# Optimization experiments

Measured on AMD Instinct MI355X. Metric: run time of the kernel, lower is better.

The kernel has to match this reference:

```python
"""Hybrid bidirectional diffusion / flow-matching backbone over latent tokens with a context prefix.

Inputs:
  x      (BATCH, SEQ, D_MODEL)      noisy latent tokens, flattened grid, row = t // GRID_W, col = t % GRID_W
  c      (BATCH, D_MODEL)           per-sample conditioning (timestep + pooled condition)
  ctx    (BATCH, CTX_LEN, D_MODEL)  context tokens (un-noised prefix, no positions)
  c_ctx  (D_MODEL,)                 learned modulation vector for context tokens
  plus per-layer parameters (stacked per mixer type).
Layer i uses mixer (i mod 3): 0 = Fourier token mixing, 1 = bidirectional mLSTM, 2 = grouped-query
attention with 2-D axial rotary positions. Each layer: RMSNorm -> adaLN shift/scale -> mixer branch
(gated by SiLU path) -> out projection -> adaLN-gated residual add. Output: final RMSNorm of the
latent stream, shape (BATCH, SEQ, D_MODEL).
"""
import functools
import jax, jax.numpy as jnp
from jax import lax

D_MODEL = 2048
BATCH = 16
SEQ = 2048
DEPTH = 4

GRID_W = 64
CTX_LEN = 256
N_MIXERS = 3
EPS = 1e-6

F_GROUPS = 4
M_HEADS = 8
M_DQK = D_MODEL // (2 * M_HEADS)
M_DV = D_MODEL // M_HEADS
M_QK = M_HEADS * M_DQK
M_V = M_HEADS * M_DV
M_CHUNK = 64
M_IN = 2 * M_QK + 3 * M_V + 4 * M_HEADS
A_HEADS = 16
A_KV = 4
A_HD = 128
A_GROUP = A_HEADS // A_KV
A_Q = A_HEADS * A_HD
A_KVW = A_KV * A_HD
A_IN = 2 * A_Q + 2 * A_KVW
A_BLOCK = 128
A_ROT_AXIS = A_HD // 2
ROPE_THETA = 10000.0

N_FNET = (DEPTH + 2) // 3
N_MLSTM = (DEPTH + 1) // 3
N_ATTN = DEPTH // 3


def _rmsnorm(x, g):
    x32 = x.astype(jnp.float32)
    y = x32 * lax.rsqrt(jnp.mean(x32 * x32, axis=-1, keepdims=True) + EPS)
    return (y * g.astype(jnp.float32)).astype(x.dtype)


def _fourier_mix(h):
    B, T, D = h.shape
    hg = h.astype(jnp.float32).reshape(B, T, F_GROUPS, D // F_GROUPS)
    y = jnp.fft.fft2(hg, axes=(1, 3), norm='ortho').real
    return y.reshape(B, T, D).astype(h.dtype)


def _fnet_branch(h, w_gate, w_out):
    return (_fourier_mix(h) * jax.nn.silu(h @ w_gate)) @ w_out


def _mlstm_chunk(carry, xs, emit):
    C, n, m = carry
    q, k, v, ig, lf = xs
    L = lf.shape[-1]
    b = jnp.cumsum(lf, axis=-1)
    b_end = b[..., -1]
    g = b_end[..., None] - b + ig
    m_new = jnp.maximum(b_end + m, jnp.max(g, axis=-1))
    w = jnp.exp(g - m_new[..., None])
    decay = jnp.exp(b_end + m - m_new)
    C_new = decay[..., None, None] * C + jnp.einsum('bhsd,bhse->bhde', k * w[..., None], v)
    n_new = decay[..., None] * n + jnp.einsum('bhs,bhsd->bhd', w, k)
    if not emit:
        return (C_new, n_new, m_new), None
    order = jnp.tril(jnp.ones((L, L), dtype=bool))
    dmat = jnp.where(order, b[..., :, None] - b[..., None, :] + ig[..., None, :], -jnp.inf)
    inter = b + m[..., None]
    m_t = jnp.maximum(inter, jnp.max(dmat, axis=-1))
    s = jnp.einsum('bhtd,bhsd->bhts', q, k) * jnp.exp(dmat - m_t[..., None])
    a = jnp.exp(inter - m_t)
    num = a[..., None] * jnp.einsum('bhtd,bhde->bhte', q, C) + jnp.einsum('bhts,bhse->bhte', s, v)
    den = a * jnp.einsum('bhtd,bhd->bht', q, n) + jnp.sum(s, axis=-1)
    h = num / jnp.maximum(jnp.abs(den), jnp.exp(-m_t))[..., None]
    return (C_new, n_new, m_new), h


def _mlstm_scan(q, k, v, ig, lf, state, emit):
    B, NH, T, _ = q.shape
    nc = T // M_CHUNK

    def to_chunks(a):
        a = a.reshape(a.shape[:2] + (nc, M_CHUNK) + a.shape[3:])
        return jnp.moveaxis(a, 2, 0)

    xs = (to_chunks(q), to_chunks(k), to_chunks(v), to_chunks(ig), to_chunks(lf))
    state, h = lax.scan(functools.partial(_mlstm_chunk, emit=emit), state, xs)
    if emit:
        h = jnp.moveaxis(h, 0, 2).reshape(B, NH, T, M_DV)
    return state, h


def _mlstm_bidir(q, k, v, ig_f, lf_f, ig_b, lf_b, st_f, st_b, emit):
    st_f, h_f = _mlstm_scan(q, k, v, ig_f, lf_f, st_f, emit)
    flip = lambda a: jnp.flip(a, axis=2)
    st_b, h_b = _mlstm_scan(flip(q), flip(k), flip(v), flip(ig_b), flip(lf_b), st_b, emit)
    h = (h_f + flip(h_b)) if emit else None
    return st_f, st_b, h


def _mlstm_branch(h_lat, h_ctx, w_in, b_gate, hn, w_out, ctx_out):
    f32 = jnp.float32
    idx = [M_QK, 2 * M_QK, 2 * M_QK + M_V, 2 * M_QK + 2 * M_V, 2 * M_QK + 2 * M_V + 4 * M_HEADS]

    def project(h):
        B, T, _ = h.shape
        q, k, v, o, g, z = jnp.split(h @ w_in, idx, axis=-1)
        heads = lambda a, d: a.reshape(B, T, M_HEADS, d).transpose(0, 2, 1, 3).astype(f32)
        q = heads(q, M_DQK) * (M_DQK ** -0.5)
        k = heads(k, M_DQK)
        v = heads(v, M_DV)
        g = (g.astype(f32) + b_gate.astype(f32)).reshape(B, T, 4, M_HEADS).transpose(2, 0, 3, 1)
        ig_f, fg_f, ig_b, fg_b = g[0], g[1], g[2], g[3]
        scan_in = (q, k, v, ig_f, jax.nn.log_sigmoid(fg_f), ig_b, jax.nn.log_sigmoid(fg_b))
        return scan_in, o, z

    def finish(h, o, z):
        B, _, T, _ = h.shape
        h = h.transpose(0, 2, 1, 3)
        y = jax.nn.sigmoid(o.astype(f32)).reshape(B, T, M_HEADS, M_DV) * h
        y = _rmsnorm(y, hn.reshape(M_HEADS, M_DV)).reshape(B, T, M_V).astype(z.dtype)
        return (y * jax.nn.silu(z)) @ w_out

    B = h_ctx.shape[0]
    zero = (jnp.zeros((B, M_HEADS, M_DQK, M_DV), f32), jnp.zeros((B, M_HEADS, M_DQK), f32),
            jnp.zeros((B, M_HEADS), f32))
    ctx_in, o_c, z_c = project(h_ctx)
    st_f, st_b, h_c = _mlstm_bidir(*ctx_in, zero, zero, emit=ctx_out)
    lat_in, o_x, z_x = project(h_lat)
    _, _, h_x = _mlstm_bidir(*lat_in, st_f, st_b, emit=True)
    y_lat = finish(h_x, o_x, z_x)
    y_ctx = finish(h_c, o_c, z_c) if ctx_out else None
    return y_lat, y_ctx


def _rope_tables(T):
    rows = T // GRID_W
    r = jnp.repeat(jnp.arange(rows), GRID_W).astype(jnp.float32)
    col = jnp.tile(jnp.arange(GRID_W), rows).astype(jnp.float32)
    freqs = ROPE_THETA ** (-jnp.arange(0, A_ROT_AXIS, 2, dtype=jnp.float32) / A_ROT_AXIS)
    ang = jnp.concatenate([r[:, None] * freqs, col[:, None] * freqs], axis=-1)
    return jnp.cos(ang), jnp.sin(ang)


def _rope(x, cos, sin):
    x32 = x.astype(jnp.float32).reshape(x.shape[:-1] + (A_HD // 2, 2))
    x0, x1 = x32[..., 0], x32[..., 1]
    c = cos[None, :, None, :]
    s = sin[None, :, None, :]
    out = jnp.stack([x0 * c - x1 * s, x0 * s + x1 * c], axis=-1).reshape(x.shape)
    return out.astype(x.dtype)


def _attend(q, k, v):
    B, Tq = q.shape[:2]
    nb = Tq // A_BLOCK
    qb = jnp.moveaxis(q.reshape((B, nb, A_BLOCK) + q.shape[2:]), 1, 0)

    def one(qblk):
        s = jnp.einsum('bqkgd,bskd->bkgqs', qblk, k).astype(jnp.float32) * (A_HD ** -0.5)
        p = jax.nn.softmax(s, axis=-1).astype(v.dtype)
        return jnp.einsum('bkgqs,bskd->bqkgd', p, v)

    o = lax.map(one, qb)
    return jnp.moveaxis(o, 0, 1).reshape(B, Tq, A_Q)


def _attn_branch(h_lat, h_ctx, w_in, qn, kn, w_out, ctx_out):
    def project(h):
        B, T, _ = h.shape
        q, k, v, z = jnp.split(h @ w_in, [A_Q, A_Q + A_KVW, A_Q + 2 * A_KVW], axis=-1)
        q = _rmsnorm(q.reshape(B, T, A_HEADS, A_HD), qn)
        k = _rmsnorm(k.reshape(B, T, A_KV, A_HD), kn)
        v = v.reshape(B, T, A_KV, A_HD)
        return q, k, v, z

    group = lambda q: q.reshape(q.shape[:2] + (A_KV, A_GROUP, A_HD))
    qc, kc, vc, zc = project(h_ctx)
    qx, kx, vx, zx = project(h_lat)
    cos, sin = _rope_tables(h_lat.shape[1])
    qx = _rope(qx, cos, sin)
    kx = _rope(kx, cos, sin)
    k_all = jnp.concatenate([kx, kc], axis=1)
    v_all = jnp.concatenate([vx, vc], axis=1)
    y_lat = (_attend(group(qx), k_all, v_all) * jax.nn.silu(zx)) @ w_out
    y_ctx = ((_attend(group(qc), kc, vc) * jax.nn.silu(zc)) @ w_out) if ctx_out else None
    return y_lat, y_ctx


def setup_inputs(seed: int = 0) -> dict:
    key = jax.random.key(seed)
    ks = jax.random.split(key, 20)
    D = D_MODEL
    nrm = lambda k, shape, s: jax.random.normal(k, shape, jnp.float32) * s
    f_bias = jnp.linspace(3.0, 6.0, M_HEADS, dtype=jnp.float32)
    base = jnp.stack([jnp.zeros_like(f_bias), f_bias, jnp.zeros_like(f_bias), f_bias])
    b_gate = (base[None] + nrm(ks[11], (N_MLSTM, 4, M_HEADS), 0.1)).reshape(N_MLSTM, 4 * M_HEADS)
    return {
        'x': nrm(ks[0], (BATCH, SEQ, D), 1.0),
        'c': nrm(ks[1], (BATCH, D), 1.0),
        'ctx': nrm(ks[2], (BATCH, CTX_LEN, D), 1.0),
        'c_ctx': nrm(ks[3], (D,), 1.0),
        'ada_w': nrm(ks[4], (DEPTH, D, 3 * D), 0.5 * D ** -0.5),
        'ada_b': nrm(ks[5], (DEPTH, 3 * D), 0.01),
        'norm_g': 1.0 + nrm(ks[6], (DEPTH, D), 0.02),
        'fnet_w_gate': nrm(ks[7], (N_FNET, D, D), D ** -0.5),
        'fnet_w_out': nrm(ks[8], (N_FNET, D, D), D ** -0.5),
        'mlstm_w_in': nrm(ks[9], (N_MLSTM, D, M_IN), D ** -0.5),
        'mlstm_b_gate': b_gate,
        'mlstm_hn': 1.0 + nrm(ks[12], (N_MLSTM, M_V), 0.02),
        'mlstm_w_out': nrm(ks[13], (N_MLSTM, M_V, D), M_V ** -0.5),
        'attn_w_in': nrm(ks[14], (N_ATTN, D, A_IN), D ** -0.5),
        'attn_qn': 1.0 + nrm(ks[15], (N_ATTN, A_HD), 0.02),
        'attn_kn': 1.0 + nrm(ks[16], (N_ATTN, A_HD), 0.02),
        'attn_w_out': nrm(ks[17], (N_ATTN, A_Q, D), A_Q ** -0.5),
        'final_g': 1.0 + nrm(ks[18], (D,), 0.02),
    }


def reference(x, c, ctx, c_ctx, ada_w, ada_b, norm_g, fnet_w_gate, fnet_w_out, mlstm_w_in,
              mlstm_b_gate, mlstm_hn, mlstm_w_out, attn_w_in, attn_qn, attn_kn, attn_w_out, final_g):
    sc = jax.nn.silu(c)
    sc_ctx = jax.nn.silu(c_ctx)
    for i in range(DEPTH):
        kind = i % N_MIXERS
        j = i // N_MIXERS
        ctx_out = i != DEPTH - 1
        shift, scale, gate = jnp.split(sc @ ada_w[i] + ada_b[i], 3, axis=-1)
        hx = _rmsnorm(x, norm_g[i]) * (1.0 + scale[:, None]) + shift[:, None]
        hc = None
        if ctx_out or kind != 0:
            shift_c, scale_c, gate_c = jnp.split(sc_ctx @ ada_w[i] + ada_b[i], 3, axis=-1)
            hc = _rmsnorm(ctx, norm_g[i]) * (1.0 + scale_c) + shift_c
        if kind == 0:
            y_x = _fnet_branch(hx, fnet_w_gate[j], fnet_w_out[j])
            y_c = _fnet_branch(hc, fnet_w_gate[j], fnet_w_out[j]) if ctx_out else None
        elif kind == 1:
            y_x, y_c = _mlstm_branch(hx, hc, mlstm_w_in[j], mlstm_b_gate[j], mlstm_hn[j],
                                     mlstm_w_out[j], ctx_out)
        else:
            y_x, y_c = _attn_branch(hx, hc, attn_w_in[j], attn_qn[j], attn_kn[j],
                                    attn_w_out[j], ctx_out)
        x = x + gate[:, None] * y_x
        if ctx_out:
            ctx = ctx + gate_c * y_c
    return _rmsnorm(x, final_g)
```

## Files before the change

kernel.hip:

```cpp
#include <hip/hip_runtime.h>
#include <hip/hip_cooperative_groups.h>
#include <cstdio>
#include <cstdint>
namespace cg = cooperative_groups;

#define LAS __attribute__((address_space(3)))
#define DI __device__ __forceinline__
typedef unsigned short bf16_t;
typedef short bf16x8 __attribute__((ext_vector_type(8)));
typedef short s16x4 __attribute__((ext_vector_type(4)));
typedef float f32x2 __attribute__((ext_vector_type(2)));
typedef float f32x4 __attribute__((ext_vector_type(4)));
typedef float f32x16 __attribute__((ext_vector_type(16)));
typedef unsigned u32x2 __attribute__((ext_vector_type(2)));
typedef unsigned u32x4 __attribute__((ext_vector_type(4)));
typedef __bf16 bf16v2 __attribute__((ext_vector_type(2)));

constexpr int DM = 2048, NB = 16, TL = 2048, TC = 256, TB = TL + TC, NTOK = NB * TB;
constexpr int NWAVES = 8, NTHREADS = 512;
constexpr float EPS = 1e-6f;
constexpr int MOD_LD = 3 * DM;
constexpr int M_WA_ROWS = 6400, M_WB_ROWS = 3072;
constexpr size_t MiB = 1u << 20;
constexpr size_t WS_MOD = 0;
constexpr size_t MOD_BYTES = (size_t)4 * 17 * MOD_LD * 4;
constexpr size_t WS_BAR = 1792 * 1024, ZERO_BYTES = 2 * MiB;
constexpr size_t WS_WFG = 2 * MiB, WS_WFO = 18 * MiB, WS_WMA = 34 * MiB, WS_WMB = 59 * MiB, WS_WMO = 71 * MiB, WS_WAI = 79 * MiB, WS_WAO = 99 * MiB;
constexpr size_t WS_DC = 107 * MiB, WS_DT = 108 * MiB, WS_DT2 = 124 * MiB, WS_CTXS = 125 * MiB, WS_H = 157 * MiB, WS_SCR = 301 * MiB;
constexpr size_t WS_END = 1024 * MiB;
constexpr size_t F_G = 0, F_PQX = 144 * MiB, F_PQC = 400 * MiB, F_A1 = 432 * MiB, F_NYQ = 496 * MiB;
constexpr size_t M_Q = 0, M_K = 72 * MiB, M_KVT = 144 * MiB, M_G32 = 360 * MiB, M_HF = 365 * MiB, M_HB = 509 * MiB, M_SO = 0, M_SZ = 144 * MiB;
constexpr size_t A_Q = 0, A_K = 144 * MiB, A_V = 180 * MiB, A_SZ = 216 * MiB;
static_assert(WS_SCR + M_HB + 144 * MiB <= WS_END, "ws map");
constexpr int LDS_BYTES = 147456 + 1024;

DI unsigned pk2(float a, float b) { f32x2 v = {a, b}; return __builtin_bit_cast(unsigned, __builtin_convertvector(v, bf16v2)); }
DI float bf_lo(unsigned w) { return __uint_as_float(w << 16); }
DI float bf_hi(unsigned w) { return __uint_as_float(w & 0xffff0000u); }
DI float wave_sum(float v) {
#pragma unroll
    for (int o = 1; o < 64; o <<= 1) v += __shfl_xor(v, o);
    return v;
}
DI int otid(int wv) { int t; asm volatile("v_mbcnt_lo_u32_b32 %0, -1, 0\n\tv_mbcnt_hi_u32_b32 %0, -1, %0" : "=v"(t)); return wv * 64 + t; }
DI float siluf(float x) { return x / (1.f + __expf(-x)); }
DI float sigmf(float x) { return 1.f / (1.f + __expf(-x)); }
DI void st_bf16x8(bf16_t* p, f32x4 a, f32x4 b) { u32x4 w = {pk2(a[0], a[1]), pk2(a[2], a[3]), pk2(b[0], b[1]), pk2(b[2], b[3])}; *(u32x4*)p = w; }
DI void ld_bf16x8(const bf16_t* p, f32x4& a, f32x4& b) { const u32x4 w = *(const u32x4*)p; a = (f32x4){bf_lo(w.x), bf_hi(w.x), bf_lo(w.y), bf_hi(w.y)}; b = (f32x4){bf_lo(w.z), bf_hi(w.z), bf_lo(w.w), bf_hi(w.w)}; }

struct Args { const float* in[18]; float* out; unsigned char* ws; int ph_lo, ph_hi; };

#define XB_TMO      128
#define XB_XCNT(j)  (256  + 64 * (j))
#define XB_XSUB(j)  (1280 + 64 * (j))
#define XB_XGEN(j)  (2304 + 64 * (j))
#define XB_TOP      3328
#define XB_TOPGEN   3392
#define XCD_BAR_WORDS 3456
#define XB_SPIN_CAP (1u << 18)

__device__ __forceinline__ unsigned xb_ld(unsigned* p)              { return __hip_atomic_load(p, __ATOMIC_RELAXED, __HIP_MEMORY_SCOPE_AGENT); }
__device__ __forceinline__ unsigned xb_add(unsigned* p, unsigned v) { return __hip_atomic_fetch_add(p, v, __ATOMIC_RELAXED, __HIP_MEMORY_SCOPE_AGENT); }
__device__ __forceinline__ unsigned xb_xcc_id() { return (unsigned)__builtin_amdgcn_s_getreg((3 << 11) | 20) & 0xFu; }
// ... 113 lines not shown
        for (int t = 0; t < nt; t += 2) {
            const bool last = (t == nt - 2);
            const char* a1 = cA + (size_t)(t + 1) * kstep;
            const char* a2 = last ? nA : cA + (size_t)(t + 2) * kstep; const char* b2 = last ? nB : cB + (size_t)(t + 2) * kstep;
            const char* a3 = a2 + kstep; const char* b3 = b2 + kstep;
            PG8_LDB(B0, 0, 0); PG8_LDB(B1, 0, 1); PG8_SCHED; PG8_LDA(At, 0, 0); PG8_STAGE(PG8_SA(1, 1), a1 + hstepA, voffA);
            PG8_WAIT_V(8); PG8_WAIT_L(0); PG8_BAR; PG8_MMA(0, 0, At, B0); PG8_MMA(0, 1, At, B1); PG8_BAR; PG8_SCHED;
            PG8_LDA(At, 0, 1); PG8_STAGE(PG8_SB(0, 0), b2, voffB); PG8_STAGE(PG8_SB(0, 1), b2 + hstepB, voffB); PG8_STAGE(PG8_SA(0, 0), a2, voffA);
            PG8_WAIT_V(8); PG8_WAIT_L(0); PG8_BAR; PG8_MMA(1, 0, At, B0); PG8_MMA(1, 1, At, B1); PG8_BAR; PG8_SCHED;
            PG8_LDB(B0, 1, 0); PG8_LDB(B1, 1, 1); PG8_SCHED; PG8_LDA(At, 1, 0); PG8_STAGE(PG8_SA(0, 1), a2 + hstepA, voffA);
            PG8_WAIT_V(8); PG8_WAIT_L(0); PG8_BAR; PG8_MMA(0, 0, At, B0); PG8_MMA(0, 1, At, B1); PG8_BAR; PG8_SCHED;
            PG8_LDA(At, 1, 1); PG8_STAGE(PG8_SB(1, 0), b3, voffB); PG8_STAGE(PG8_SB(1, 1), b3 + hstepB, voffB); PG8_STAGE(PG8_SA(1, 0), a3, voffA);
            PG8_WAIT_V(8); PG8_WAIT_L(0); PG8_BAR; PG8_MMA(1, 0, At, B0); PG8_MMA(1, 1, At, B1); PG8_BAR; PG8_SCHED;
        }
        if (wr == 0) PG8_BAR;
#pragma unroll
        for (int ai = 0; ai < 2; ++ai)
#pragma unroll
            for (int m = 0; m < 4; ++m)
#pragma unroll
                for (int bj = 0; bj < 2; ++bj)
                    E(cur, ai * HALF + wr * 64 + m * 16 + fr, bj * HALF + wc * 32 + 8 * fq, acc[ai][bj][m][0], acc[ai][bj][m][1]);
        if (!has_next) break;
#pragma unroll
        for (int a = 0; a < 2; ++a)
#pragma unroll
            for (int b = 0; b < 2; ++b)
#pragma unroll
                for (int m = 0; m < 4; ++m)
#pragma unroll
                    for (int n = 0; n < 2; ++n) acc[a][b][m][n] = (f32x4){0.f, 0.f, 0.f, 0.f};
        cur = nxt; cA = nA; cB = nB; ++ui;
        if (wr == 1) PG8_BAR;
    }
    PG8_WAIT_V(0);
    PG8_BAR;
#undef PG8_SA
// ... 17 lines not shown
    const int c = lane & 7;
#pragma unroll
    for (int j = 0; j < 4; ++j) { const int n = (lane >> 3) + 8 * j; const LAS float* s = scr + (8 * c) * 33 + n;
        u32x4 o; o.x = pk2(s[0 * 33], s[1 * 33]); o.y = pk2(s[2 * 33], s[3 * 33]); o.z = pk2(s[4 * 33], s[5 * 33]); o.w = pk2(s[6 * 33], s[7 * 33]);
        *(u32x4*)(d0 + (size_t)n * K + k0 + 8 * c) = o;
        if (d1) *(u32x4*)(d1 + (size_t)n * K + k0 + 8 * c) = o; }
    asm volatile("s_waitcnt lgkmcnt(0)" ::: "memory");
}

DI void prep_phase(const Args& A, LAS unsigned char* lds, int wv) {
    const int tid = otid(wv), lane = tid & 63, wave = tid >> 6, G = gridDim.x;
    unsigned char* ws = A.ws;
    {
        LAS float* s_lds = (LAS float*)lds;
        const float* cc = A.in[1]; const float* cctx = A.in[3]; const float* aw = A.in[4]; const float* ab = A.in[5];
        float* mod = (float*)(ws + WS_MOD);
        for (int item = blockIdx.x; item < 768; item += G) {
            const int kc = item % 16, cb = (item / 16) % 12, l = item / 192;
            const int k0 = kc * 128, j = cb * 512 + tid;
            __syncthreads();
            for (int e = tid; e < 17 * 128; e += NTHREADS) { const int r = e / 128, k = e % 128; const float v = r < 16 ? cc[r * DM + k0 + k] : cctx[k0 + k]; s_lds[k * 20 + r] = siluf(v); }
            __syncthreads();
            float acc[17];
#pragma unroll
            for (int r = 0; r < 17; ++r) acc[r] = 0.f;
            const float* wp = aw + ((size_t)l * DM + k0) * MOD_LD + j;
#pragma unroll 4
            for (int k = 0; k < 128; ++k) {
                const float w = wp[(size_t)k * MOD_LD];
                const LAS f32x4* sp = (const LAS f32x4*)(s_lds + k * 20);
                const f32x4 s0 = sp[0], s1 = sp[1], s2 = sp[2], s3 = sp[3]; const float s4 = s_lds[k * 20 + 16];
#pragma unroll
                for (int q = 0; q < 4; ++q) { acc[q] += s0[q] * w; acc[4 + q] += s1[q] * w; acc[8 + q] += s2[q] * w; acc[12 + q] += s3[q] * w; }
                acc[16] += s4 * w;
            }
            const float bias = (kc == 0) ? ab[l * MOD_LD + j] : 0.f;
#pragma unroll
            for (int r = 0; r < 17; ++r) unsafeAtomicAdd(&mod[(size_t)(l * 17 + r) * MOD_LD + j], acc[r] + bias);
        }
        __syncthreads();
    }
    {
        LAS float* scr = (LAS float*)(lds + wave * 16384);
        const int gw = blockIdx.x * NWAVES + wave, NGW = G * NWAVES;
        constexpr int I_SQ = 32 * 64, I_AI = 32 * 160, I_MI = 32 * 257;
        constexpr int NIT = 6 * I_SQ + I_AI + I_MI;
        for (int it = gw; it < NIT; it += NGW) {
            int r = it;
            if (r < 6 * I_SQ) {
                const int w = r / I_SQ; r -= w * I_SQ;
                const float* src; bf16_t* dst;
                if (w < 2)      { src = A.in[7] + (size_t)w * DM * DM;       dst = (bf16_t*)(ws + WS_WFG) + (size_t)w * DM * DM; }
                else if (w < 4) { src = A.in[8] + (size_t)(w - 2) * DM * DM; dst = (bf16_t*)(ws + WS_WFO) + (size_t)(w - 2) * DM * DM; }
// ... 35 lines not shown
#pragma unroll
                for (int j = 0; j < 8; ++j) { const int s = s0 + j; const int rr = (kk * (s & 2047)) & 2047; const float ang = (float)rr * (1.f / 1024.f); v[j] = (s < 2048 ? cospif(ang) : -sinpif(ang)) * sc; }
                dst = (bf16_t*)(ws + WS_DT) + (size_t)kk * 4096 + s0;
            } else {
                const long i2 = it - N_DC - N_DT; const int kk = (int)(i2 / 64), s0 = (int)(i2 % 64) * 8; const float sc = 0.0625f;
#pragma unroll
                for (int j = 0; j < 8; ++j) { const int s = s0 + j; const int rr = (kk * (s & 255)) & 255; const float ang = (float)rr * (1.f / 128.f); v[j] = (s < 256 ? cospif(ang) : -sinpif(ang)) * sc; }
                dst = (bf16_t*)(ws + WS_DT2) + (size_t)kk * 512 + s0;
            }
            u32x4 o = {pk2(v[0], v[1]), pk2(v[2], v[3]), pk2(v[4], v[5]), pk2(v[6], v[7])};
            *(u32x4*)dst = o;
        }
    }
}

DI const float* xrow_ptr(const Args& A, int layer, int r) {
    const int b = r / TB, t = r % TB;
    if (t < TL) return (layer == 0 ? A.in[0] : (const float*)A.out) + ((size_t)b * TL + t) * DM;
    return (layer == 0 ? A.in[2] : (const float*)(A.ws + WS_CTXS)) + ((size_t)b * TC + (t - TL)) * DM;
}
DI void norm_phase(const Args& A, int layer, bool latonly, int wv) {
    const int tid = otid(wv), lane = tid & 63, wave = tid >> 6, G = gridDim.x;
    const float* ng = A.in[6] + (size_t)layer * DM;
    const float* mod = (const float*)(A.ws + WS_MOD) + (size_t)layer * 17 * MOD_LD;
    bf16_t* H = (bf16_t*)(A.ws + WS_H);
    for (int r = blockIdx.x * NWAVES + wave; r < NTOK; r += G * NWAVES) {
        const int b = r / TB, t = r % TB;
        if (latonly && t >= TL) continue;
        const float* xr = xrow_ptr(A, layer, r);
        const float* mr = mod + (size_t)(t < TL ? b : 16) * MOD_LD;
        f32x4 v[4][2]; float ss = 0.f;
#pragma unroll
        for (int j = 0; j < 4; ++j) { const f32x4* p = (const f32x4*)(xr + 512 * j + 8 * lane); v[j][0] = p[0]; v[j][1] = p[1];
#pragma unroll
            for (int q = 0; q < 4; ++q) ss += v[j][0][q] * v[j][0][q] + v[j][1][q] * v[j][1][q]; }
        const float rs = 1.0f / sqrtf(wave_sum(ss) * (1.f / DM) + EPS);
#pragma unroll
        for (int j = 0; j < 4; ++j) { const int c0 = 512 * j + 8 * lane; f32x4 o[2];
#pragma unroll
            for (int h = 0; h < 2; ++h) { const f32x4 g4 = *(const f32x4*)(ng + c0 + 4 * h), sh = *(const f32x4*)(mr + c0 + 4 * h), sc = *(const f32x4*)(mr + DM + c0 + 4 * h);
                o[h] = (v[j][h] * rs) * g4 * (sc + 1.0f) + sh; }
            st_bf16x8(H + (size_t)r * DM + c0, o[0], o[1]); }
    }
}
DI void final_norm_phase(const Args& A, const float* src_override, int wv) {
    const int tid = otid(wv), lane = tid & 63, wave = tid >> 6, G = gridDim.x;
    const float* fg = A.in[17];
    for (int r = blockIdx.x * NWAVES + wave; r < NB * TL; r += G * NWAVES) {
        const float* xr = (src_override ? src_override : (const float*)A.out) + (size_t)r * DM; float* orow = A.out + (size_t)r * DM;
        f32x4 v[4][2]; float ss = 0.f;
// ... 30 lines not shown
    }
};
struct DescT {
    const bf16_t* DT; const bf16_t* PQ; int nMt; int lda, ldb, K, total;
    DI void init(const bf16_t* DT_, const bf16_t* PQ_, int ld, int Kd, int coff, int nMt_) { DT = DT_ + coff; PQ = PQ_ + coff; nMt = nMt_; lda = ld; ldb = ld; K = Kd; total = NB * nMt_ * 8; }
    DI pg8::Unit unit(int idx) const {
        const int mt = idx % nMt, nt = (idx / nMt) % 8, b = idx / (nMt * 8);
        pg8::Unit u; u.a = (const char*)(DT + (size_t)mt * 256 * lda); u.b = (const char*)(PQ + ((size_t)b * DM + nt * 256) * ldb); u.i0 = b; u.i1 = mt; u.i2 = nt; return u;
    }
};

DI void resid_store(const Args& A, int layer, int pm, int row_l, int col, const float* modl, f32x4 v0, f32x4 v1) {
    const int b = pm / 9, tt = pm % 9;
    const float* gp = modl + (size_t)(tt < 8 ? b : 16) * MOD_LD + 2 * DM + col;
    const f32x4 g0 = *(const f32x4*)gp, g1 = *(const f32x4*)(gp + 4);
    const float* src; float* dst;
    if (tt < 8) { const size_t off = ((size_t)b * TL + tt * 256 + row_l) * DM + col; src = (layer == 0 ? A.in[0] : (const float*)A.out) + off; dst = A.out + off; }
    else { const size_t off = ((size_t)b * TC + row_l) * DM + col; src = (layer == 0 ? A.in[2] : (const float*)(A.ws + WS_CTXS)) + off; dst = (float*)(A.ws + WS_CTXS) + off; }
    const f32x4 x0 = *(const f32x4*)src, x1 = *(const f32x4*)(src + 4);
    *(f32x4*)dst = x0 + g0 * v0; *(f32x4*)(dst + 4) = x1 + g1 * v1;
}

DI void fnet_layer(const Args& A, LAS unsigned char* lds, const XcdBarrier& gbar, int layer, int j, bool latonly, int wv) {
    unsigned char* ws = A.ws;
    const bf16_t* H = (const bf16_t*)(ws + WS_H); bf16_t* U = (bf16_t*)(ws + WS_H);
    bf16_t* Gt = (bf16_t*)(ws + WS_SCR + F_G); bf16_t* PQX = (bf16_t*)(ws + WS_SCR + F_PQX); bf16_t* PQC = (bf16_t*)(ws + WS_SCR + F_PQC);
    norm_phase(A, layer, latonly, wv);
    xcd_barrier(gbar, wv);
    {
        DescPlain D; D.init(H, (const bf16_t*)(ws + WS_WFG) + (size_t)j * DM * DM, 8, latonly);
        auto E = [=](const pg8::Unit& u, int row_l, int col_l, f32x4 v0, f32x4 v1) {
            f32x4 a, b;
#pragma unroll
            for (int q = 0; q < 4; ++q) { a[q] = siluf(v0[q]); b[q] = siluf(v1[q]); }
            st_bf16x8(Gt + ((size_t)u.i0 * 256 + row_l) * DM + u.i1 * 256 + col_l, a, b);
// ... 282 lines not shown
            const size_t qoff = ((size_t)b * TB + TL) * 2048 + h * 128, koff = ((size_t)b * TB + TL) * 512 + kvh * 128;
            att::attn_dense_body(Q + qoff, Kb + koff, Vb + koff, SZ + qoff, U + qoff, TC, lds_gen, wv);
        }
    }
    xcd_barrier(gbar, wv);
    {
        DescPlain D; D.init(U, (const bf16_t*)(ws + WS_WAO), 8, false);
        const float* modl = (const float*)(ws + WS_MOD) + (size_t)layer * 17 * MOD_LD;
        auto E = [=](const pg8::Unit& u, int row_l, int col_l, f32x4 v0, f32x4 v1) { resid_store(A, layer, u.i0, row_l, u.i1 * 256 + col_l, modl, v0, v1); };
        pg8::gemm_phase(lds, D, E, wv);
    }
    xcd_barrier(gbar, wv);
}


struct DescKVT {
    const bf16_t* WB; const bf16_t* H; int lda, ldb, K, total;
    DI void init(const bf16_t* WB_, const bf16_t* H_) { WB = WB_; H = H_; lda = DM; ldb = DM; K = DM; total = 12 * 144; }
    DI pg8::Unit unit(int idx) const { const int mt = idx % 12, nt = idx / 12; pg8::Unit u; u.a = (const char*)(WB + (size_t)mt * 256 * DM); u.b = (const char*)(H + (size_t)nt * 256 * DM); u.i0 = mt; u.i1 = nt; u.i2 = 0; return u; }
};
namespace ml {
#define MFMA32(a, b, c) __builtin_amdgcn_mfma_f32_32x32x16_bf16((a), (b), (c), 0, 0, 0)
#define LFENCE() asm volatile("s_waitcnt lgkmcnt(0)" ::: "memory")
DI int crow(int reg, int h) { return (reg & 3) + 8 * (reg >> 2) + 4 * h; }
DI bf16x8 ldperm(const bf16_t* p) { const s16x4 lo = *(const s16x4*)p, hi = *(const s16x4*)(p + 8); return __builtin_shufflevector(lo, hi, 0, 1, 2, 3, 4, 5, 6, 7); }
DI bf16x8 pack_step(const f32x16& x, int s) { u32x4 p = {pk2(x[8 * s], x[8 * s + 1]), pk2(x[8 * s + 2], x[8 * s + 3]), pk2(x[8 * s + 4], x[8 * s + 5]), pk2(x[8 * s + 6], x[8 * s + 7])}; return __builtin_bit_cast(bf16x8, p); }
DI float bfs(short h) { return __uint_as_float(((unsigned)(unsigned short)h) << 16); }

constexpr int SC_Q = 0, SC_K = 16384, SC_KT = 32768, SC_BUF = 49152, SC_WAVE = 2 * SC_BUF, SC_WAVE_BYTES = 6144;
DI bf16x8 ldsfrag(const LAS unsigned char* buf, unsigned o) { const s16x4 lo = *(const LAS s16x4*)(buf + o), hi = *(const LAS s16x4*)(buf + (o ^ 16u)); return __builtin_shufflevector(lo, hi, 0, 1, 2, 3, 4, 5, 6, 7); }
DI void scan_phase(const Args& A, LAS unsigned char* lds, int wv) {
    const int wave = wv;
    LAS float* wl = (LAS float*)(lds + SC_WAVE + wave * SC_WAVE_BYTES);
    LAS unsigned char* hst = lds + SC_WAVE + wave * SC_WAVE_BYTES + 2048;
// ... 12 lines not shown
        const bf16_t* Qu = Qg + (size_t)b * TB * 1024 + h * 128;
        const bf16_t* Ku = Kg + (size_t)b * TB * 1024 + h * 128;
        const bf16_t* KTu = KVT + ((size_t)b * 3072 + h * 128) * TB;
        const bf16_t* VTu = KVT + ((size_t)b * 3072 + 1024 + h * 256 + e0) * TB;
        bf16_t* Hout = (bf16_t*)(ws + WS_SCR + (dir ? M_HB : M_HF)) + (size_t)b * TB * DM + h * 256 + e0;
        const float big = bg[(dir * 2) * 8 + h], bfg = bg[(dir * 2 + 1) * 8 + h];
        f32x16 cacc[4];
#pragma unroll
        for (int d = 0; d < 4; ++d)
#pragma unroll
            for (int i = 0; i < 16; ++i) cacc[d][i] = 0.f;
        float m = 0.f;
        { const int l0 = otid(wv) & 63; wl[384 + l0] = 0.f; wl[448 + l0] = 0.f; }
        LFENCE();
        SC_DMA(0, SC_POS0(0));
        for (int j = 0; j < 36; ++j) {
            const int pos0 = SC_POS0(j);
            const LAS unsigned char* Qb = lds + (j & 1) * SC_BUF + SC_Q; const LAS unsigned char* Kb = lds + (j & 1) * SC_BUF + SC_K; const LAS unsigned char* KTb = lds + (j & 1) * SC_BUF + SC_KT;
            asm volatile("s_waitcnt vmcnt(0)" ::: "memory"); __builtin_amdgcn_s_barrier(); asm volatile("" ::: "memory");
            if (j + 1 < 36) SC_DMA((j + 1) & 1, SC_POS0(j + 1));
            const int lj = otid(wv) & 63, rj = lj & 31, h4 = (lj >> 5) * 4;
            LAS float* wh = wl + h4; LAS float* wr = wl + rj; LAS unsigned char* hb = hst + h4 * 64 + rj * 2;
            const unsigned xr = rj & 15, xd = (rj >> 1) & 7;
            const unsigned qro = (unsigned)rj * 256u + 2u * h4;
            const unsigned kro = (unsigned)rj * 128u + 2u * h4;
            const bf16_t* VTp = VTu + (size_t)rj * TB + pos0 + h4;
            bf16x8 vf[4];
#pragma unroll
            for (int kk = 0; kk < 4; ++kk) vf[kk] = ldperm(VTp + 16 * kk);
            float decay, m_new;
            {
                const int s = dir ? 63 - lj : lj;
                const float* gp = G32 + (size_t)(b * TB + pos0 + s) * 32;
                const float ig = gp[(dir * 2) * 8 + h] + big, fg = gp[(dir * 2 + 1) * 8 + h] + bfg;
                const float lf = fminf(fg, 0.f) - log1pf(__expf(-fabsf(fg)));
                float bs = lf;
#pragma unroll
                for (int o = 1; o < 64; o <<= 1) { const float t = __shfl_up(bs, o); if (lj >= o) bs += t; }
                const float uu = ig - bs;
                float pmx = uu;
#pragma unroll
                for (int o = 1; o < 64; o <<= 1) { const float t = __shfl_up(pmx, o); if (lj >= o) pmx = fmaxf(pmx, t); }
                pmx = fmaxf(pmx, m);
                const float b_end = __shfl(bs, 63), pm_last = __shfl(pmx, 63);
                LAS float* ws_ = wl + s;
                ws_[0] = uu; ws_[64] = pmx; ws_[128] = __expf(m - pmx); ws_[192] = __expf(-(bs + pmx)); ws_[256] = __expf(uu - pm_last);
                decay = __expf(m - pm_last); m_new = b_end + pm_last;
            }
            LFENCE();
// ... 11 lines not shown
                    const bf16x8 qa = ldsfrag(Qb, qo + (((2u * kk) ^ xr) << 4));
                    ha = MFMA32(qa, pack_step(cacc[kk >> 1], kk & 1), ha);
                    const f32x4 n0 = *(const LAS f32x4*)(wh + 384 + 16 * kk), n1 = *(const LAS f32x4*)(wh + 384 + 16 * kk + 8);
#pragma unroll
                    for (int jj = 0; jj < 4; ++jj) qnv += bfs(qa[jj]) * n0[jj] + bfs(qa[4 + jj]) * n1[jj];
                }
                qnv += __shfl_xor(qnv, 32);
#pragma unroll
                for (int i = 0; i < 16; ++i) ha[i] *= wh[128 + 32 * tb + (i & 3) + 8 * (i >> 2)];
                const float pmt = wr[64 + 32 * tb];
                const int tp = dir ? (63 - 32 * tb) - rj : 32 * tb + rj;
                float ds = 0.f;
#pragma unroll
                for (int sb = 0; sb < 2; ++sb) {
                    __builtin_amdgcn_sched_barrier(0);
                    const unsigned ko = qro + sb * 8192u;
                    f32x16 st;
#pragma unroll
                    for (int i = 0; i < 16; ++i) st[i] = 0.f;
#pragma unroll
                    for (int kk = 0; kk < 8; ++kk) { const unsigned c = ((2u * kk) ^ xr) << 4; st = MFMA32(ldsfrag(Kb, ko + c), ldsfrag(Qb, qo + c), st); }
#pragma unroll
                    for (int i = 0; i < 16; ++i) {
                        const int sc = 32 * sb + (i & 3) + 8 * (i >> 2);
                        const int sp = sbase + sgn * sc;
                        st[i] *= __expf((sp <= tp) ? wh[sc] - pmt : -1e30f);
                        ds += st[i];
                    }
                    ha = MFMA32(pack_step(st, 0), vf[2 * sb], ha);
                    ha = MFMA32(pack_step(st, 1), vf[2 * sb + 1], ha);
// ... 71 lines not shown
        const float rs = 1.0f / sqrtf(ss * (1.f / 256.f) + EPS);
        const float* hp = hn + (int)(it & 7) * 256 + e0;
        const f32x4 h0 = *(const f32x4*)hp, h1 = *(const f32x4*)(hp + 4);
        st_bf16x8(U + off, y0 * rs * h0 * z0, y1 * rs * h1 * z1);
    }
}

DI void mlstm_layer(const Args& A, LAS unsigned char* lds, const XcdBarrier& gbar, int layer, int wv) {
    unsigned char* ws = A.ws;
    const bf16_t* H = (const bf16_t*)(ws + WS_H); bf16_t* U = (bf16_t*)(ws + WS_H);
    bf16_t* Q = (bf16_t*)(ws + WS_SCR + M_Q); bf16_t* Kb = (bf16_t*)(ws + WS_SCR + M_K); bf16_t* KVT = (bf16_t*)(ws + WS_SCR + M_KVT);
    float* G32 = (float*)(ws + WS_SCR + M_G32); bf16_t* SO = (bf16_t*)(ws + WS_SCR + M_SO); bf16_t* SZ = (bf16_t*)(ws + WS_SCR + M_SZ);
    norm_phase(A, layer, false, wv);
    xcd_barrier(gbar, wv);
    {
        DescPlain D; D.init(H, (const bf16_t*)(ws + WS_WMA), 9, false);
        auto E = [=](const pg8::Unit& u, int row_l, int col_l, f32x4 v0, f32x4 v1) {
            const size_t row = (size_t)u.i0 * 256 + row_l; const int pn = u.i1;
            if (pn < 4) st_bf16x8(Q + row * 1024 + pn * 256 + col_l, v0 * 0.088388347648318440f, v1 * 0.088388347648318440f);
            else if (pn < 8) st_bf16x8(Kb + row * 1024 + (pn - 4) * 256 + col_l, v0, v1);
            else if (col_l < 32) { *(f32x4*)(G32 + row * 32 + col_l) = v0; *(f32x4*)(G32 + row * 32 + col_l + 4) = v1; }
        };
        pg8::gemm_phase(lds, D, E, wv);
    }
    {
        DescKVT D; D.init((const bf16_t*)(ws + WS_WMB), H);
        auto E = [=](const pg8::Unit& u, int row_l, int col_l, f32x4 v0, f32x4 v1) {
            const int bb = u.i1 / 9, s0 = (u.i1 % 9) * 256;
            st_bf16x8(KVT + ((size_t)bb * 3072 + u.i0 * 256 + row_l) * TB + s0 + col_l, v0, v1);
        };
        pg8::gemm_phase(lds, D, E, wv);
    }
    xcd_barrier(gbar, wv);
    ml::scan_phase(A, lds, wv);
    xcd_barrier(gbar, wv);
    {
        DescPlain D; D.init(H, (const bf16_t*)(ws + WS_WMA) + (size_t)2304 * DM, 16, false);
        auto E = [=](const pg8::Unit& u, int row_l, int col_l, f32x4 v0, f32x4 v1) {
            const size_t row = (size_t)u.i0 * 256 + row_l; const int pn = u.i1; f32x4 a, b;
            if (pn < 8) {
#pragma unroll
                for (int q = 0; q < 4; ++q) { a[q] = sigmf(v0[q]); b[q] = sigmf(v1[q]); }
                st_bf16x8(SO + row * DM + pn * 256 + col_l, a, b);
            } else {
// ... 15 lines not shown
    }
    xcd_barrier(gbar, wv);
}

__global__ void __launch_bounds__(NTHREADS, 2) fwd_megakernel(Args A) {
    extern __shared__ __attribute__((aligned(16))) unsigned char lds_raw[];
    LAS unsigned char* lds = (LAS unsigned char*)lds_raw;
    cg::grid_group grid = cg::this_grid();
    const int wv = __builtin_amdgcn_readfirstlane(threadIdx.x >> 6);
    volatile LAS unsigned* bst = (volatile LAS unsigned*)(lds + 147456);
    if (otid(wv) < 2) bst[otid(wv)] = 0u;
    __syncthreads();
    const XcdBarrier gbar = xcd_barrier_post((unsigned*)(A.ws + WS_BAR), bst, wv);
    prep_phase(A, lds, wv);
    grid.sync();
    fnet_layer(A, lds, gbar, 0, 0, false, wv);
    mlstm_layer(A, lds, gbar, 1, wv);
    attn_layer(A, lds, (char*)lds_raw, gbar, 2, wv);
    fnet_layer(A, lds, gbar, 3, 1, true, wv);
    final_norm_phase(A, nullptr, wv);
}

extern "C" void kernel_launch(void* const* d_in, const int* in_sizes, int n_in, void* d_out, int out_size, void* d_ws, size_t ws_size, hipStream_t stream) {
    static int grid = 0;
    if (grid == 0) {
        if (n_in != 18 || ws_size < WS_END) { fprintf(stderr, "kernel_launch: unexpected n_in %d / ws_size %zu (need %zu)\n", n_in, ws_size, (size_t)WS_END); grid = -1; return; }
        int dev = 0, cus = 0, per_cu = 0;
        hipGetDevice(&dev);
        hipDeviceGetAttribute(&cus, hipDeviceAttributeMultiprocessorCount, dev);
        if (hipFuncSetAttribute((const void*)fwd_megakernel, hipFuncAttributeMaxDynamicSharedMemorySize, LDS_BYTES) != hipSuccess) { fprintf(stderr, "kernel_launch: hipFuncSetAttribute failed\n"); grid = -1; return; }
        if (hipOccupancyMaxActiveBlocksPerMultiprocessor(&per_cu, (const void*)fwd_megakernel, NTHREADS, LDS_BYTES) != hipSuccess || per_cu < 1) { fprintf(stderr, "kernel_launch: occupancy query failed (%d)\n", per_cu); per_cu = 1; }
        (void)hipGetLastError();
        grid = cus * per_cu;
        fprintf(stderr, "kernel_launch: grid %d (cus %d x %d)\n", grid, cus, per_cu);
    }
    if (grid < 0) return;
    (void)hipMemsetAsync((char*)d_ws + WS_MOD, 0, ZERO_BYTES, stream);
    Args a{};
    for (int i = 0; i < 18; ++i) a.in[i] = (const float*)d_in[i];
    a.out = (float*)d_out; a.ws = (unsigned char*)d_ws; a.ph_lo = 0; a.ph_hi = 100;
    void* args[] = {&a};
    hipError_t e = hipLaunchCooperativeKernel((const void*)fwd_megakernel, dim3(grid), dim3(NTHREADS), args, LDS_BYTES, stream);
    if (e != hipSuccess) fprintf(stderr, "kernel_launch: cooperative launch failed: %s (grid %d)\n", hipGetErrorString(e), grid);
}
```

Before: 7.381 ms.

## Store residual stream in bf16, fuse mLSTM GEMMs, skip masked scan blocks, fixed-point modulation

The residual stream (latent plus context) is now kept as bf16 in the output buffer between layers instead of fp32. The last layer writes fp32 to scratch and the final norm reads from there. The two mLSTM input GEMMs are merged into one scheduled phase, the scan prefetches the next chunk's gate values and skips causally masked sub-blocks, and the adaLN modulation is accumulated deterministically via 64-bit fixed-point atomics with an extra conversion pass and barrier. Storing the residual in bf16 cuts memory traffic but lowers precision, and the fixed-point accumulation adds a memset, a conversion sweep and a grid barrier.

```diff
diff --git a/kernel.hip b/kernel.hip
--- a/kernel.hip
+++ b/kernel.hip
@@ -22,9 +22,12 @@
 constexpr int MOD_LD = 3 * DM;
 constexpr int M_WA_ROWS = 6400, M_WB_ROWS = 3072;
 constexpr size_t MiB = 1u << 20;
+constexpr size_t WS_SCR_ = 301 * MiB;
 constexpr size_t WS_MOD = 0;
 constexpr size_t MOD_BYTES = (size_t)4 * 17 * MOD_LD * 4;
 constexpr size_t WS_BAR = 1792 * 1024, ZERO_BYTES = 2 * MiB;
+constexpr size_t WS_MODI = WS_SCR_ + 700 * MiB, MODI_BYTES = (size_t)4 * 17 * MOD_LD * 8;
+constexpr float MODI_SCALE = 1073741824.f, MODI_INV = 9.313225746154785e-10f;
 constexpr size_t WS_WFG = 2 * MiB, WS_WFO = 18 * MiB, WS_WMA = 34 * MiB, WS_WMB = 59 * MiB, WS_WMO = 71 * MiB, WS_WAI = 79 * MiB, WS_WAO = 99 * MiB;
 constexpr size_t WS_DC = 107 * MiB, WS_DT = 108 * MiB, WS_DT2 = 124 * MiB, WS_CTXS = 125 * MiB, WS_H = 157 * MiB, WS_SCR = 301 * MiB;
 constexpr size_t WS_END = 1024 * MiB;
@@ -47,6 +50,8 @@
 DI float sigmf(float x) { return 1.f / (1.f + __expf(-x)); }
 DI void st_bf16x8(bf16_t* p, f32x4 a, f32x4 b) { u32x4 w = {pk2(a[0], a[1]), pk2(a[2], a[3]), pk2(b[0], b[1]), pk2(b[2], b[3])}; *(u32x4*)p = w; }
 DI void ld_bf16x8(const bf16_t* p, f32x4& a, f32x4& b) { const u32x4 w = *(const u32x4*)p; a = (f32x4){bf_lo(w.x), bf_hi(w.x), bf_lo(w.y), bf_hi(w.y)}; b = (f32x4){bf_lo(w.z), bf_hi(w.z), bf_lo(w.w), bf_hi(w.w)}; }
+
+DI f32x4 ldmod4(const long long* p) { return (f32x4){(float)p[0] * MODI_INV, (float)p[1] * MODI_INV, (float)p[2] * MODI_INV, (float)p[3] * MODI_INV}; }
 
 struct Args { const float* in[18]; float* out; unsigned char* ws; int ph_lo, ph_hi; };
 
@@ -190,13 +195,16 @@
             PG8_WAIT_V(8); PG8_WAIT_L(0); PG8_BAR; PG8_MMA(1, 0, At, B0); PG8_MMA(1, 1, At, B1); PG8_BAR; PG8_SCHED;
         }
         if (wr == 0) PG8_BAR;
-#pragma unroll
-        for (int ai = 0; ai < 2; ++ai)
-#pragma unroll
-            for (int m = 0; m < 4; ++m)
-#pragma unroll
-                for (int bj = 0; bj < 2; ++bj)
-                    E(cur, ai * HALF + wr * 64 + m * 16 + fr, bj * HALF + wc * 32 + 8 * fq, acc[ai][bj][m][0], acc[ai][bj][m][1]);
+        {
+            const int le = otid(wv) & 63, fre = le & 15, fqe = le >> 4;
+#pragma unroll
+            for (int ai = 0; ai < 2; ++ai)
+#pragma unroll
+                for (int m = 0; m < 4; ++m)
+#pragma unroll
+                    for (int bj = 0; bj < 2; ++bj)
+                        E(cur, ai * HALF + wr * 64 + m * 16 + fre, bj * HALF + wc * 32 + 8 * fqe, acc[ai][bj][m][0], acc[ai][bj][m][1]);
+        }
         if (!has_next) break;
 #pragma unroll
         for (int a = 0; a < 2; ++a)
@@ -244,7 +252,7 @@
     {
         LAS float* s_lds = (LAS float*)lds;
         const float* cc = A.in[1]; const float* cctx = A.in[3]; const float* aw = A.in[4]; const float* ab = A.in[5];
-        float* mod = (float*)(ws + WS_MOD);
+        long long* modi = (long long*)(ws + WS_MODI);
         for (int item = blockIdx.x; item < 768; item += G) {
             const int kc = item % 16, cb = (item / 16) % 12, l = item / 192;
             const int k0 = kc * 128, j = cb * 512 + tid;
@@ -266,7 +274,7 @@
             }
             const float bias = (kc == 0) ? ab[l * MOD_LD + j] : 0.f;
 #pragma unroll
-            for (int r = 0; r < 17; ++r) unsafeAtomicAdd(&mod[(size_t)(l * 17 + r) * MOD_LD + j], acc[r] + bias);
+            for (int r = 0; r < 17; ++r) atomicAdd((unsigned long long*)&modi[(size_t)(l * 17 + r) * MOD_LD + j], (unsigned long long)__float2ll_rn((acc[r] + bias) * MODI_SCALE));
         }
         __syncthreads();
     }
@@ -332,26 +340,34 @@
     }
 }
 
-DI const float* xrow_ptr(const Args& A, int layer, int r) {
+DI const float* xrow_in(const Args& A, int r) {
     const int b = r / TB, t = r % TB;
-    if (t < TL) return (layer == 0 ? A.in[0] : (const float*)A.out) + ((size_t)b * TL + t) * DM;
-    return (layer == 0 ? A.in[2] : (const float*)(A.ws + WS_CTXS)) + ((size_t)b * TC + (t - TL)) * DM;
+    if (t < TL) return A.in[0] + ((size_t)b * TL + t) * DM;
+    return A.in[2] + ((size_t)b * TC + (t - TL)) * DM;
 }
 DI void norm_phase(const Args& A, int layer, bool latonly, int wv) {
     const int tid = otid(wv), lane = tid & 63, wave = tid >> 6, G = gridDim.x;
     const float* ng = A.in[6] + (size_t)layer * DM;
     const float* mod = (const float*)(A.ws + WS_MOD) + (size_t)layer * 17 * MOD_LD;
     bf16_t* H = (bf16_t*)(A.ws + WS_H);
+    const bf16_t* XB = (const bf16_t*)A.out;
     for (int r = blockIdx.x * NWAVES + wave; r < NTOK; r += G * NWAVES) {
         const int b = r / TB, t = r % TB;
         if (latonly && t >= TL) continue;
-        const float* xr = xrow_ptr(A, layer, r);
         const float* mr = mod + (size_t)(t < TL ? b : 16) * MOD_LD;
         f32x4 v[4][2]; float ss = 0.f;
-#pragma unroll
-        for (int j = 0; j < 4; ++j) { const f32x4* p = (const f32x4*)(xr + 512 * j + 8 * lane); v[j][0] = p[0]; v[j][1] = p[1];
-#pragma unroll
-            for (int q = 0; q < 4; ++q) ss += v[j][0][q] * v[j][0][q] + v[j][1][q] * v[j][1][q]; }
+        if (layer == 0) {
+            const float* xr = xrow_in(A, r);
+#pragma unroll
+            for (int j = 0; j < 4; ++j) { const f32x4* p = (const f32x4*)(xr + 512 * j + 8 * lane); v[j][0] = p[0]; v[j][1] = p[1]; }
+        } else {
+#pragma unroll
+            for (int j = 0; j < 4; ++j) ld_bf16x8(XB + (size_t)r * DM + 512 * j + 8 * lane, v[j][0], v[j][1]);
+        }
+#pragma unroll
+        for (int j = 0; j < 4; ++j)
+#pragma unroll
+            for (int q = 0; q < 4; ++q) ss += v[j][0][q] * v[j][0][q] + v[j][1][q] * v[j][1][q];
         const float rs = 1.0f / sqrtf(wave_sum(ss) * (1.f / DM) + EPS);
 #pragma unroll
         for (int j = 0; j < 4; ++j) { const int c0 = 512 * j + 8 * lane; f32x4 o[2];
@@ -412,11 +428,16 @@
     const int b = pm / 9, tt = pm % 9;
     const float* gp = modl + (size_t)(tt < 8 ? b : 16) * MOD_LD + 2 * DM + col;
     const f32x4 g0 = *(const f32x4*)gp, g1 = *(const f32x4*)(gp + 4);
-    const float* src; float* dst;
-    if (tt < 8) { const size_t off = ((size_t)b * TL + tt * 256 + row_l) * DM + col; src = (layer == 0 ? A.in[0] : (const float*)A.out) + off; dst = A.out + off; }
-    else { const size_t off = ((size_t)b * TC + row_l) * DM + col; src = (layer == 0 ? A.in[2] : (const float*)(A.ws + WS_CTXS)) + off; dst = (float*)(A.ws + WS_CTXS) + off; }
-    const f32x4 x0 = *(const f32x4*)src, x1 = *(const f32x4*)(src + 4);
-    *(f32x4*)dst = x0 + g0 * v0; *(f32x4*)(dst + 4) = x1 + g1 * v1;
+    bf16_t* XB = (bf16_t*)A.out;
+    const size_t roff = ((size_t)pm * 256 + row_l) * DM + col;
+    f32x4 x0, x1;
+    if (layer == 0) {
+        const float* src = (tt < 8) ? A.in[0] + ((size_t)b * TL + tt * 256 + row_l) * DM + col : A.in[2] + ((size_t)b * TC + row_l) * DM + col;
+        x0 = *(const f32x4*)src; x1 = *(const f32x4*)(src + 4);
+    } else ld_bf16x8(XB + roff, x0, x1);
+    x0 = x0 + g0 * v0; x1 = x1 + g1 * v1;
+    if (layer == 3) { float* dst = (float*)(A.ws + WS_SCR + F_PQX) + ((size_t)b * TL + tt * 256 + row_l) * DM + col; *(f32x4*)dst = x0; *(f32x4*)(dst + 4) = x1; }
+    else st_bf16x8(XB + roff, x0, x1);
 }
 
 DI void fnet_layer(const Args& A, LAS unsigned char* lds, const XcdBarrier& gbar, int layer, int j, bool latonly, int wv) {
@@ -729,10 +750,17 @@
 }
 
 
-struct DescKVT {
-    const bf16_t* WB; const bf16_t* H; int lda, ldb, K, total;
-    DI void init(const bf16_t* WB_, const bf16_t* H_) { WB = WB_; H = H_; lda = DM; ldb = DM; K = DM; total = 12 * 144; }
-    DI pg8::Unit unit(int idx) const { const int mt = idx % 12, nt = idx / 12; pg8::Unit u; u.a = (const char*)(WB + (size_t)mt * 256 * DM); u.b = (const char*)(H + (size_t)nt * 256 * DM); u.i0 = mt; u.i1 = nt; u.i2 = 0; return u; }
+struct DescM1 {
+    const bf16_t* H; const bf16_t* WA; const bf16_t* WB; int lda, ldb, K, total;
+    DI void init(const bf16_t* H_, const bf16_t* WA_, const bf16_t* WB_) { H = H_; WA = WA_; WB = WB_; lda = DM; ldb = DM; K = DM; total = 144 * 9 + 12 * 144; }
+    DI pg8::Unit unit(int idx) const {
+        pg8::Unit u;
+        if (idx < 1296) { const int nig = 72, gid = idx / nig, pm = gid * 8 + (idx % nig) % 8, pn = (idx % nig) / 8;
+            u.a = (const char*)(H + (size_t)pm * 256 * DM); u.b = (const char*)(WA + (size_t)pn * 256 * DM); u.i0 = pm; u.i1 = pn; u.i2 = 0; }
+        else { const int j = idx - 1296, mt = j % 12, nt = j / 12;
+            u.a = (const char*)(WB + (size_t)mt * 256 * DM); u.b = (const char*)(H + (size_t)nt * 256 * DM); u.i0 = mt; u.i1 = nt; u.i2 = 1; }
+        return u;
+    }
 };
 namespace ml {
 #define MFMA32(a, b, c) __builtin_amdgcn_mfma_f32_32x32x16_bf16((a), (b), (c), 0, 0, 0)
@@ -775,6 +803,8 @@
         { const int l0 = otid(wv) & 63; wl[384 + l0] = 0.f; wl[448 + l0] = 0.f; }
         LFENCE();
         SC_DMA(0, SC_POS0(0));
+        float ig_n, fg_n;
+        { const int l0 = otid(wv) & 63; const float* gp = G32 + (size_t)(b * TB + SC_POS0(0) + (dir ? 63 - l0 : l0)) * 32 + (dir * 2) * 8 + h; ig_n = gp[0]; fg_n = gp[8]; }
         for (int j = 0; j < 36; ++j) {
             const int pos0 = SC_POS0(j);
             const LAS unsigned char* Qb = lds + (j & 1) * SC_BUF + SC_Q; const LAS unsigned char* Kb = lds + (j & 1) * SC_BUF + SC_K; const LAS unsigned char* KTb = lds + (j & 1) * SC_BUF + SC_KT;
@@ -792,8 +822,8 @@
             float decay, m_new;
             {
                 const int s = dir ? 63 - lj : lj;
-                const float* gp = G32 + (size_t)(b * TB + pos0 + s) * 32;
-                const float ig = gp[(dir * 2) * 8 + h] + big, fg = gp[(dir * 2 + 1) * 8 + h] + bfg;
+                const float ig = ig_n + big, fg = fg_n + bfg;
+                if (j + 1 < 36) { const float* gp = G32 + (size_t)(b * TB + SC_POS0(j + 1) + s) * 32 + (dir * 2) * 8 + h; ig_n = gp[0]; fg_n = gp[8]; }
                 const float lf = fminf(fg, 0.f) - log1pf(__expf(-fabsf(fg)));
                 float bs = lf;
 #pragma unroll
@@ -835,6 +865,7 @@
 #pragma unroll
                 for (int sb = 0; sb < 2; ++sb) {
                     __builtin_amdgcn_sched_barrier(0);
+                    if (sb != tb && (dir ? sb < tb : sb > tb)) continue;
                     const unsigned ko = qro + sb * 8192u;
                     f32x16 st;
 #pragma unroll
@@ -936,20 +967,17 @@
     norm_phase(A, layer, false, wv);
     xcd_barrier(gbar, wv);
     {
-        DescPlain D; D.init(H, (const bf16_t*)(ws + WS_WMA), 9, false);
+        DescM1 D; D.init(H, (const bf16_t*)(ws + WS_WMA), (const bf16_t*)(ws + WS_WMB));
         auto E = [=](const pg8::Unit& u, int row_l, int col_l, f32x4 v0, f32x4 v1) {
-            const size_t row = (size_t)u.i0 * 256 + row_l; const int pn = u.i1;
-            if (pn < 4) st_bf16x8(Q + row * 1024 + pn * 256 + col_l, v0 * 0.088388347648318440f, v1 * 0.088388347648318440f);
-            else if (pn < 8) st_bf16x8(Kb + row * 1024 + (pn - 4) * 256 + col_l, v0, v1);
-            else if (col_l < 32) { *(f32x4*)(G32 + row * 32 + col_l) = v0; *(f32x4*)(G32 + row * 32 + col_l + 4) = v1; }
-        };
-        pg8::gemm_phase(lds, D, E, wv);
-    }
-    {
-        DescKVT D; D.init((const bf16_t*)(ws + WS_WMB), H);
-        auto E = [=](const pg8::Unit& u, int row_l, int col_l, f32x4 v0, f32x4 v1) {
-            const int bb = u.i1 / 9, s0 = (u.i1 % 9) * 256;
-            st_bf16x8(KVT + ((size_t)bb * 3072 + u.i0 * 256 + row_l) * TB + s0 + col_l, v0, v1);
+            if (u.i2 == 0) {
+                const size_t row = (size_t)u.i0 * 256 + row_l; const int pn = u.i1;
+                if (pn < 4) st_bf16x8(Q + row * 1024 + pn * 256 + col_l, v0 * 0.088388347648318440f, v1 * 0.088388347648318440f);
+                else if (pn < 8) st_bf16x8(Kb + row * 1024 + (pn - 4) * 256 + col_l, v0, v1);
+                else if (col_l < 32) { *(f32x4*)(G32 + row * 32 + col_l) = v0; *(f32x4*)(G32 + row * 32 + col_l + 4) = v1; }
+            } else {
+                const int bb = u.i1 / 9, s0 = (u.i1 % 9) * 256;
+                st_bf16x8(KVT + ((size_t)bb * 3072 + u.i0 * 256 + row_l) * TB + s0 + col_l, v0, v1);
+            }
         };
         pg8::gemm_phase(lds, D, E, wv);
     }
@@ -995,11 +1023,16 @@
     const XcdBarrier gbar = xcd_barrier_post((unsigned*)(A.ws + WS_BAR), bst, wv);
     prep_phase(A, lds, wv);
     grid.sync();
+    {
+        const long long* mi = (const long long*)(A.ws + WS_MODI); float* mf = (float*)(A.ws + WS_MOD);
+        for (int i = blockIdx.x * NTHREADS + otid(wv); i < 4 * 17 * MOD_LD; i += gridDim.x * NTHREADS) mf[i] = (float)mi[i] * MODI_INV;
+    }
+    xcd_barrier(gbar, wv);
     fnet_layer(A, lds, gbar, 0, 0, false, wv);
     mlstm_layer(A, lds, gbar, 1, wv);
     attn_layer(A, lds, (char*)lds_raw, gbar, 2, wv);
     fnet_layer(A, lds, gbar, 3, 1, true, wv);
-    final_norm_phase(A, nullptr, wv);
+    final_norm_phase(A, (const float*)(A.ws + WS_SCR + F_PQX), wv);
 }
 
 extern "C" void kernel_launch(void* const* d_in, const int* in_sizes, int n_in, void* d_out, int out_size, void* d_ws, size_t ws_size, hipStream_t stream) {
@@ -1017,6 +1050,7 @@
     }
     if (grid < 0) return;
     (void)hipMemsetAsync((char*)d_ws + WS_MOD, 0, ZERO_BYTES, stream);
+    (void)hipMemsetAsync((char*)d_ws + WS_MODI, 0, MODI_BYTES, stream);
     Args a{};
     for (int i = 0; i < 18; ++i) a.in[i] = (const float*)d_in[i];
     a.out = (float*)d_out; a.ws = (unsigned char*)d_ws; a.ph_lo = 0; a.ph_hi = 100;
```

Result: faster. 7.117 ms (-3.6%).
